# Kernel optimization log

Hardware: AMD Instinct MI355X
Metric: run time of the kernel (lower is better)

## Reference

```python
import math
import jax, jax.numpy as jnp
from jax import lax

D_MODEL = 1024
BATCH = 16
SEQ = 256
DEPTH = 4
DEC_BATCH = 4
DEC_SEQ = 1024
PAST_LEN = 512

GRID_W = 64
N_MIXERS = 2
N_HYENA_LAYERS = (DEPTH + N_MIXERS - 1) // N_MIXERS
N_ATTN_LAYERS = DEPTH // N_MIXERS
HEAD_DIM = 128
N_HEADS = D_MODEL // HEAD_DIM
N_KV_HEADS = 2
GROUP = N_HEADS // N_KV_HEADS
QKV_DIM = (N_HEADS + 2 * N_KV_HEADS) * HEAD_DIM
Q_BLOCK = 128
ROPE_THETA = 10000.0
D_FF = ((8 * D_MODEL + 3 * 256 - 1) // (3 * 256)) * 256
N_BANDS = 16
FILTER_EMB = 1 + 2 * N_BANDS
FILTER_HIDDEN = 64
DECAY_TARGET = 1e-2
FAST_DECAY_PCT = 0.3
SLOW_DECAY_PCT = 1.5
MIN_DECAY = math.log(DECAY_TARGET) / SLOW_DECAY_PCT
MAX_DECAY = math.log(DECAY_TARGET) / FAST_DECAY_PCT
EPS = 1e-6


def rmsnorm(x, g):
    x32 = x.astype(jnp.float32)
    y = x32 * lax.rsqrt(jnp.mean(x32 * x32, axis=-1, keepdims=True) + EPS)
    return (y * g.astype(jnp.float32)).astype(x.dtype)


def adaln(cond, w, b):
    m = jax.nn.silu(cond) @ w + b
    return jnp.split(m[..., None, :], 6, axis=-1)


def modulate(x, g, shift, scale):
    return rmsnorm(x, g) * (1.0 + scale) + shift


def short_conv3(z, w, b):
    zp = jnp.pad(z, ((0, 0), (1, 1), (0, 0)))
    return zp[:, :-2] * w[0] + zp[:, 1:-1] * w[1] + zp[:, 2:] * w[2] + b


def hyena_filters(L, w1, b1, freq, w2, b2, w3):
    f32 = jnp.float32
    t = jnp.arange(L, dtype=f32) / L
    bands = jnp.arange(1, N_BANDS + 1, dtype=f32)
    ang = 2.0 * math.pi * t[:, None] * bands[None, :]
    feats = jnp.concatenate([t[:, None], jnp.cos(ang), jnp.sin(ang)], axis=-1)
    freq = freq.astype(f32)
    h = jnp.sin(freq[0] * (feats @ w1.astype(f32) + b1.astype(f32)))
    h = jnp.sin(freq[1] * (h @ w2.astype(f32) + b2.astype(f32)))
    h = h @ w3.astype(f32)
    deltas = jnp.abs(jnp.linspace(MIN_DECAY, MAX_DECAY, D_MODEL, dtype=f32))
    window = jnp.exp(-t[:, None] * deltas[None, :])
    h_f = h[:, :D_MODEL] * window
    h_b = h[:, D_MODEL:] * window * (jnp.arange(L) > 0).astype(f32)[:, None]
    norm = jnp.sqrt(jnp.sum(h_f * h_f + h_b * h_b, axis=0, keepdims=True) + EPS)
    return h_f / norm, h_b / norm


def bidir_long_conv(u, h_f, h_b, bias):
    L = u.shape[1]
    n = 2 * L
    u32 = u.astype(jnp.float32)
    Hf = jnp.fft.rfft(h_f, n=n, axis=0)
    Hb = jnp.fft.rfft(h_b, n=n, axis=0)
    y_f = jnp.fft.irfft(jnp.fft.rfft(u32, n=n, axis=1) * Hf, n=n, axis=1)[:, :L]
    y_b = jnp.flip(jnp.fft.irfft(jnp.fft.rfft(jnp.flip(u32, axis=1), n=n, axis=1) * Hb, n=n, axis=1)[:, :L], axis=1)
    return (y_f + y_b + u32 * bias.astype(jnp.float32)).astype(u.dtype)


def hyena_mixer(h, w_in, conv_w, conv_b, f_w1, f_b1, f_freq, f_w2, f_b2, f_w3, bias, w_out):
    L = h.shape[1]
    z = short_conv3(h @ w_in, conv_w, conv_b)
    x0, x1, v = jnp.split(z, 3, axis=-1)
    h_f, h_b = hyena_filters(L, f_w1, f_b1, f_freq, f_w2, f_b2, f_w3)
    y = x0 * bidir_long_conv(x1 * v, h_f, h_b, bias)
    return y @ w_out


def qkv_heads(h, w_qkv, q_g, k_g):
    B, T, _ = h.shape
    qkv = h @ w_qkv
    q = qkv[..., :N_HEADS * HEAD_DIM].reshape(B, T, N_HEADS, HEAD_DIM)
    k = qkv[..., N_HEADS * HEAD_DIM:(N_HEADS + N_KV_HEADS) * HEAD_DIM].reshape(B, T, N_KV_HEADS, HEAD_DIM)
    v = qkv[..., (N_HEADS + N_KV_HEADS) * HEAD_DIM:].reshape(B, T, N_KV_HEADS, HEAD_DIM)
    return rmsnorm(q, q_g), rmsnorm(k, k_g), v


def axial_rope_tables(T):
    ROWS = T // GRID_W
    row = jnp.repeat(jnp.arange(ROWS), GRID_W).astype(jnp.float32)
    col = jnp.tile(jnp.arange(GRID_W), ROWS).astype(jnp.float32)
    half = HEAD_DIM // 2
    freqs = ROPE_THETA ** (-jnp.arange(0, half, 2, dtype=jnp.float32) / half)
    ang = jnp.concatenate([row[:, None] * freqs[None, :], col[:, None] * freqs[None, :]], axis=-1)
    return jnp.cos(ang), jnp.sin(ang)


def apply_rope(x, cos, sin):
    B, T, H, Dh = x.shape
    xr = x.astype(jnp.float32).reshape(B, T, H, Dh // 2, 2)
    a, b = xr[..., 0], xr[..., 1]
    c = cos[None, :, None, :]
    s = sin[None, :, None, :]
    out = jnp.stack([a * c - b * s, a * s + b * c], axis=-1)
    return out.reshape(B, T, H, Dh).astype(x.dtype)


def block_attention(q, k, v):
    B, Tq, _, _ = q.shape
    nblk = Tq // Q_BLOCK
    scale = HEAD_DIM ** -0.5
    qb = q.reshape(B, nblk, Q_BLOCK, N_KV_HEADS, GROUP, HEAD_DIM).swapaxes(0, 1)
    k32 = k.astype(jnp.float32)

    def one_block(qblk):
        s = jnp.einsum('bqkgd,bskd->bkgqs', qblk.astype(jnp.float32), k32) * scale
        p = jax.nn.softmax(s, axis=-1)
        return jnp.einsum('bkgqs,bskd->bqkgd', p.astype(v.dtype), v)

    o = lax.map(one_block, qb)
    return o.swapaxes(0, 1).reshape(B, Tq, N_HEADS * HEAD_DIM)


def swiglu(h, wg, wu, wd):
    return (jax.nn.silu(h @ wg) * (h @ wu)) @ wd


def setup_inputs(seed: int = 0) -> dict:
    key = jax.random.key(seed)
    ks = jax.random.split(key, 32)
    f32 = jnp.float32

    def nrm(k, shape, s):
        return jax.random.normal(k, shape, f32) * s

    D = D_MODEL
    NH, NA = N_HYENA_LAYERS, N_ATTN_LAYERS
    return {
        "x_prompt": nrm(ks[0], (BATCH, SEQ, D), 1.0),
        "x_sample": nrm(ks[1], (DEC_BATCH, DEC_SEQ, D), 1.0),
        "cache_k": nrm(ks[2], (DEC_BATCH, NA, PAST_LEN, N_KV_HEADS, HEAD_DIM), 1.0),
        "cache_v": nrm(ks[3], (DEC_BATCH, NA, PAST_LEN, N_KV_HEADS, HEAD_DIM), 1.0),
        "c": nrm(ks[4], (DEC_BATCH, D), 1.0),
        "c_ctx": nrm(ks[5], (D,), 1.0),
        "mod_w": nrm(ks[6], (DEPTH, D, 6 * D), 0.5 * D ** -0.5),
        "mod_b": nrm(ks[7], (DEPTH, 6 * D), 0.02),
        "norm_mix": 1.0 + nrm(ks[8], (DEPTH, D), 0.02),
        "norm_ffn": 1.0 + nrm(ks[9], (DEPTH, D), 0.02),
        "hy_w_in": nrm(ks[10], (NH, D, 3 * D), D ** -0.5),
        "hy_conv_w": nrm(ks[11], (NH, 3, 3 * D), 3 ** -0.5),
        "hy_conv_b": nrm(ks[12], (NH, 3 * D), 0.02),
        "hy_f_w1": nrm(ks[13], (NH, FILTER_EMB, FILTER_HIDDEN), FILTER_EMB ** -0.5),
        "hy_f_b1": nrm(ks[14], (NH, FILTER_HIDDEN), 0.02),
        "hy_f_freq": 1.0 + nrm(ks[15], (NH, 2, FILTER_HIDDEN), 0.02),
        "hy_f_w2": nrm(ks[16], (NH, FILTER_HIDDEN, FILTER_HIDDEN), FILTER_HIDDEN ** -0.5),
        "hy_f_b2": nrm(ks[17], (NH, FILTER_HIDDEN), 0.02),
        "hy_f_w3": nrm(ks[18], (NH, FILTER_HIDDEN, 2 * D), FILTER_HIDDEN ** -0.5),
        "hy_bias": nrm(ks[19], (NH, D), 0.1),
        "hy_w_out": nrm(ks[20], (NH, D, D), D ** -0.5),
        "at_w_qkv": nrm(ks[21], (NA, D, QKV_DIM), D ** -0.5),
        "at_q_norm": 1.0 + nrm(ks[22], (NA, HEAD_DIM), 0.02),
        "at_k_norm": 1.0 + nrm(ks[23], (NA, HEAD_DIM), 0.02),
        "at_w_out": nrm(ks[24], (NA, N_HEADS * HEAD_DIM, D), (N_HEADS * HEAD_DIM) ** -0.5),
        "ffn_w_gate": nrm(ks[25], (DEPTH, D, D_FF), D ** -0.5),
        "ffn_w_up": nrm(ks[26], (DEPTH, D, D_FF), D ** -0.5),
        "ffn_w_down": nrm(ks[27], (DEPTH, D_FF, D), D_FF ** -0.5),
        "final_norm": 1.0 + nrm(ks[28], (D,), 0.02),
    }


def reference(x_prompt, x_sample, cache_k, cache_v, c, c_ctx,
              mod_w, mod_b, norm_mix, norm_ffn,
              hy_w_in, hy_conv_w, hy_conv_b, hy_f_w1, hy_f_b1, hy_f_freq, hy_f_w2, hy_f_b2, hy_f_w3,
              hy_bias, hy_w_out,
              at_w_qkv, at_q_norm, at_k_norm, at_w_out,
              ffn_w_gate, ffn_w_up, ffn_w_down, final_norm):
    y_p = x_prompt
    y_s = x_sample
    cos_s, sin_s = axial_rope_tables(y_s.shape[1])
    new_k_list, new_v_list = [], []

    for i in range(DEPTH):
        sh_p, sc_p, g_p, sh2_p, sc2_p, g2_p = adaln(c_ctx, mod_w[i], mod_b[i])
        sh_s, sc_s, g_s, sh2_s, sc2_s, g2_s = adaln(c, mod_w[i], mod_b[i])
        h_p = modulate(y_p, norm_mix[i], sh_p, sc_p)
        h_s = modulate(y_s, norm_mix[i], sh_s, sc_s)
        j = i // N_MIXERS
        if i % N_MIXERS == 0:
            hy = (hy_w_in[j], hy_conv_w[j], hy_conv_b[j], hy_f_w1[j], hy_f_b1[j], hy_f_freq[j],
                  hy_f_w2[j], hy_f_b2[j], hy_f_w3[j], hy_bias[j], hy_w_out[j])
            m_p = hyena_mixer(h_p, *hy)
            m_s = hyena_mixer(h_s, *hy)
        else:
            q_p, k_p, v_p = qkv_heads(h_p, at_w_qkv[j], at_q_norm[j], at_k_norm[j])
            new_k_list.append(k_p)
            new_v_list.append(v_p)
            m_p = block_attention(q_p, k_p, v_p) @ at_w_out[j]
            q_s, k_s, v_s = qkv_heads(h_s, at_w_qkv[j], at_q_norm[j], at_k_norm[j])
            q_s = apply_rope(q_s, cos_s, sin_s)
            k_s = apply_rope(k_s, cos_s, sin_s)
            k_all = jnp.concatenate([k_s, cache_k[:, j]], axis=1)
            v_all = jnp.concatenate([v_s, cache_v[:, j]], axis=1)
            m_s = block_attention(q_s, k_all, v_all) @ at_w_out[j]
        y_p = y_p + g_p * m_p
        y_s = y_s + g_s * m_s
        f_p = modulate(y_p, norm_ffn[i], sh2_p, sc2_p)
        f_s = modulate(y_s, norm_ffn[i], sh2_s, sc2_s)
        y_p = y_p + g2_p * swiglu(f_p, ffn_w_gate[i], ffn_w_up[i], ffn_w_down[i])
        y_s = y_s + g2_s * swiglu(f_s, ffn_w_gate[i], ffn_w_up[i], ffn_w_down[i])

    y_prompt = rmsnorm(y_p, final_norm)
    y_sample = rmsnorm(y_s, final_norm)
    new_k = jnp.stack(new_k_list, axis=1)
    new_v = jnp.stack(new_v_list, axis=1)
    return (y_prompt, y_sample, new_k, new_v)
```

## Files before the change

### kernel.hip

```cpp
#include <hip/hip_runtime.h>
#include <hip/hip_cooperative_groups.h>
#include <cstdio>
#include <cstdint>
namespace cg = cooperative_groups;

typedef unsigned short bf16_t;
typedef short bf16x8 __attribute__((ext_vector_type(8)));
typedef float f32x4 __attribute__((ext_vector_type(4)));
typedef unsigned u32x4 __attribute__((ext_vector_type(4)));
typedef float f32x16 __attribute__((ext_vector_type(16)));

constexpr int D = 1024, MTOK = 8192, NPR = 4096;
constexpr int DFF = 2816, QKVD = 1536;
constexpr float EPS = 1e-6f;
constexpr float MIN_DECAY = -3.0701134573253944f, MAX_DECAY = -15.350567286626972f;

constexpr size_t MiB = 1u << 20;
constexpr size_t WS_MOD = 1 * MiB, WS_MODP = 2 * MiB, WS_FSQP = 6 * MiB, WS_RNORM = 7 * MiB, WS_FILT = 8 * MiB;
constexpr size_t WS_WIN = 28 * MiB, WS_WHO = 40 * MiB, WS_WQKV = 44 * MiB, WS_WAO = 50 * MiB, WS_WGU = 54 * MiB, WS_WDN = 98 * MiB;
constexpr size_t WS_Y = 120 * MiB, WS_XN = 152 * MiB, WS_R = 168 * MiB;
constexpr size_t WS_ZT = WS_R, WS_YG = WS_R + 48 * MiB, WS_P1 = WS_R + 64 * MiB;
constexpr size_t P1_HALF = (size_t)MTOK * D;
constexpr size_t WS_QKV = WS_R, WS_Q = WS_R + 24 * MiB, WS_KP = WS_R + 40 * MiB, WS_VP = WS_R + 42 * MiB, WS_O = WS_R + 44 * MiB;
constexpr size_t WS_H = WS_R;
// ... 4 lines not shown

constexpr int LDS_BYTES = 147456;

struct Params {
  const float* in[29];
  float* out;
  unsigned char* ws;
  int ph_lo, ph_hi;
};
enum { I_XP = 0, I_XS, I_CK, I_CV, I_C, I_CCTX, I_MODW, I_MODB, I_NMIX, I_NFFN, I_HWIN, I_HCW, I_HCB, I_FW1, I_FB1, I_FFREQ, I_FW2, I_FB2, I_FW3,
       I_HBIAS, I_HWOUT, I_WQKV, I_QN, I_KN, I_WAO, I_WG, I_WU, I_WD, I_FN };

__device__ __forceinline__ bf16_t f2bf(float f) { unsigned u = __float_as_uint(f); u += 0x7FFFu + ((u >> 16) & 1u); return (bf16_t)(u >> 16); }
__device__ __forceinline__ float bf2f(bf16_t b) { return __uint_as_float(((unsigned)b) << 16); }
__device__ __forceinline__ unsigned pack2(float lo, float hi) { return (unsigned)f2bf(lo) | ((unsigned)f2bf(hi) << 16); }
__device__ __forceinline__ float wave_sum(float v) {
#pragma unroll
  for (int o = 32; o >= 1; o >>= 1) v += __shfl_xor(v, o);
  return v;
}
__device__ __forceinline__ float wave_max(float v) {
#pragma unroll
  for (int o = 32; o >= 1; o >>= 1) v = fmaxf(v, __shfl_xor(v, o));
  return v;
}
__device__ __forceinline__ int tidx() { int t = threadIdx.x; asm volatile("" : "+v"(t)); return t; }
__device__ __forceinline__ int cond_of(int m) { return m < NPR ? 4 : ((m - NPR) >> 10); }
__device__ __forceinline__ float silu_f(float x) { return x / (1.f + expf(-x)); }
__device__ __forceinline__ float sin_rev(float r) { return __builtin_amdgcn_sinf(r - rintf(r)); }
__device__ __forceinline__ float cos_rev(float r) { return __builtin_amdgcn_cosf(r - rintf(r)); }
constexpr float INV_2PI = 0.15915494309189535f;

struct TileDesc { const float* src; bf16_t* dst; int K, N, k0, n0, mode; };
constexpr int NT_WIN = 2 * 16 * 24, NT_WHO = 2 * 16 * 8, NT_WQKV = 2 * 16 * 12, NT_WAO = 2 * 16 * 8, NT_G = 4 * 16 * 22, NT_DN = 4 * 44 * 8;
constexpr int NT_CVT = NT_WIN + NT_WHO + NT_WQKV + NT_WAO + 2 * NT_G + NT_DN;
__device__ __forceinline__ TileDesc cvt_decode(const Params& p, int t) {
  TileDesc d;
  if (t < NT_WIN) { const int l = t / (16 * 24), r = t % (16 * 24); d.src = p.in[I_HWIN] + (size_t)l * D * 3072; d.dst = (bf16_t*)(p.ws + WS_WIN) + (size_t)l * 3072 * D; d.K = D; d.N = 3072; d.k0 = (r / 24) * 64; d.n0 = (r % 24) * 128; d.mode = 0; return d; }
  t -= NT_WIN;
  if (t < NT_WHO) { const int l = t / 128, r = t % 128; d.src = p.in[I_HWOUT] + (size_t)l * D * D; d.dst = (bf16_t*)(p.ws + WS_WHO) + (size_t)l * D * D; d.K = D; d.N = D; d.k0 = (r / 8) * 64; d.n0 = (r % 8) * 128; d.mode = 0; return d; }
  t -= NT_WHO;
  if (t < NT_WQKV) { const int l = t / (16 * 12), r = t % (16 * 12); d.src = p.in[I_WQKV] + (size_t)l * D * QKVD; d.dst = (bf16_t*)(p.ws + WS_WQKV) + (size_t)l * QKVD * D; d.K = D; d.N = QKVD; d.k0 = (r / 12) * 64; d.n0 = (r % 12) * 128; d.mode = 0; return d; }
  t -= NT_WQKV;
  if (t < NT_WAO) { const int l = t / 128, r = t % 128; d.src = p.in[I_WAO] + (size_t)l * D * D; d.dst = (bf16_t*)(p.ws + WS_WAO) + (size_t)l * D * D; d.K = D; d.N = D; d.k0 = (r / 8) * 64; d.n0 = (r % 8) * 128; d.mode = 0; return d; }
  t -= NT_WAO;
  if (t < 2 * NT_G) { const int up = t >= NT_G ? 1 : 0; t -= up * NT_G; const int l = t / (16 * 22), r = t % (16 * 22);
    d.src = p.in[up ? I_WU : I_WG] + (size_t)l * D * DFF; d.dst = (bf16_t*)(p.ws + WS_WGU) + (size_t)l * 2 * DFF * D; d.K = D; d.N = DFF; d.k0 = (r / 22) * 64; d.n0 = (r % 22) * 128; d.mode = 1 + up; return d; }
  t -= 2 * NT_G;
  { const int l = t / (44 * 8), r = t % (44 * 8); d.src = p.in[I_WD] + (size_t)l * DFF * D; d.dst = (bf16_t*)(p.ws + WS_WDN) + (size_t)l * D * DFF; d.K = DFF; d.N = D; d.k0 = (r / 8) * 64; d.n0 = (r % 8) * 128; d.mode = 0; return d; }
}
__device__ __forceinline__ void cvt_load(const TileDesc& d, int tid, f32x4 (&v)[4]) {
  const int r = tid >> 5, c4 = (tid & 31) * 4;
#pragma unroll
  for (int h = 0; h < 4; ++h) v[h] = *(const f32x4*)(d.src + (size_t)(d.k0 + r + 16 * h) * d.N + d.n0 + c4);
}
__device__ __forceinline__ void cvt_to_lds(float* tile, int tid, const f32x4 (&v)[4]) {
  const int r = tid >> 5, c4 = (tid & 31) * 4;
#pragma unroll
  for (int h = 0; h < 4; ++h) { float* q = tile + (r + 16 * h) * 129 + c4; q[0] = v[h][0]; q[1] = v[h][1]; q[2] = v[h][2]; q[3] = v[h][3]; }
}
__device__ __forceinline__ void cvt_store(const TileDesc& cur, const float* tile, int tid) {
  const int n = tid >> 2, kc = (tid & 3) * 16;
  u32x4 w0, w1;
  w0.x = pack2(tile[(kc + 0) * 129 + n], tile[(kc + 1) * 129 + n]); w0.y = pack2(tile[(kc + 2) * 129 + n], tile[(kc + 3) * 129 + n]);
  w0.z = pack2(tile[(kc + 4) * 129 + n], tile[(kc + 5) * 129 + n]); w0.w = pack2(tile[(kc + 6) * 129 + n], tile[(kc + 7) * 129 + n]);
  w1.x = pack2(tile[(kc + 8) * 129 + n], tile[(kc + 9) * 129 + n]); w1.y = pack2(tile[(kc + 10) * 129 + n], tile[(kc + 11) * 129 + n]);
  w1.z = pack2(tile[(kc + 12) * 129 + n], tile[(kc + 13) * 129 + n]); w1.w = pack2(tile[(kc + 14) * 129 + n], tile[(kc + 15) * 129 + n]);
  const int ng = cur.n0 + n;
  const int row = cur.mode == 0 ? ng : ((ng >> 7) * 256 + (ng & 127) + (cur.mode == 2 ? 128 : 0));
  bf16_t* o = cur.dst + (size_t)row * cur.K + cur.k0 + kc;
  *(u32x4*)o = w0; *(u32x4*)(o + 8) = w1;
}
__device__ void cvt_all(const Params& p, float* lds_f) {
  const int tid = tidx(), G = gridDim.x;
  float* tileA = lds_f; float* tileB = lds_f + 64 * 129 + 64;
  const int t0 = blockIdx.x;
  if (t0 >= NT_CVT) return;
  TileDesc d0 = cvt_decode(p, t0), d1 = d0;
  f32x4 va[4], vb[4];
  cvt_load(d0, tid, va);
  const bool has1 = t0 + G < NT_CVT;
  if (has1) { d1 = cvt_decode(p, t0 + G); cvt_load(d1, tid, vb); }
  __syncthreads();
  for (int t = t0;; t += 2 * G) {
    cvt_to_lds(tileA, tid, va);
    const TileDesc ca = d0;
    const bool hasA = t + 2 * G < NT_CVT;
    if (hasA) { d0 = cvt_decode(p, t + 2 * G); cvt_load(d0, tid, va); }
    __syncthreads();
    cvt_store(ca, tileA, tid);
    if (t + G >= NT_CVT) break;
    cvt_to_lds(tileB, tid, vb);
    const TileDesc cb = d1;
    const bool hasB = t + 3 * G < NT_CVT;
    if (hasB) { d1 = cvt_decode(p, t + 3 * G); cvt_load(d1, tid, vb); }
    __syncthreads();
    cvt_store(cb, tileB, tid);
    if (!hasA) break;
  }
  __syncthreads();
}

constexpr int NT_MOD = 4 * 3 * 16;
__device__ void task_mod(const Params& p, int t, float* sl  ) {
  const int tid = tidx();
  const int l = t / 48, rem = t % 48, cb = rem / 16, kc = rem % 16;
  __syncthreads();
  if (tid < 320) {
    const int j = tid >> 6, k = kc * 64 + (tid & 63);
    const float x = j < 4 ? p.in[I_C][j * D + k] : p.in[I_CCTX][k];
    sl[tid] = silu_f(x);
  }
  __syncthreads();
  const int n = cb * 2048 + tid * 4;
  const float* w = p.in[I_MODW] + ((size_t)l * D + kc * 64) * 6144 + n;
  f32x4 a0 = {0.f, 0.f, 0.f, 0.f}, a1 = a0, a2 = a0, a3 = a0, a4 = a0;
#pragma unroll 8
  for (int k = 0; k < 64; ++k) {
    const f32x4 wv = *(const f32x4*)(w + (size_t)k * 6144);
    a0 += wv * sl[k]; a1 += wv * sl[64 + k]; a2 += wv * sl[128 + k]; a3 += wv * sl[192 + k]; a4 += wv * sl[256 + k];
  }
  float* o = (float*)(p.ws + WS_ZT) + ((size_t)(kc * 4 + l) * 5) * 6144 + n;
  *(f32x4*)o = a0; *(f32x4*)(o + 6144) = a1; *(f32x4*)(o + 2 * 6144) = a2; *(f32x4*)(o + 3 * 6144) = a3; *(f32x4*)(o + 4 * 6144) = a4;
}

constexpr int NT_FILT = 320;
constexpr int FL_H1 = 0, FL_H2 = 4160, FL_W1 = 8320, FL_W2 = FL_W1 + 2112, FL_W3 = FL_W2 + 4096, FL_END = FL_W3 + 16384;
__device__ void task_filt(const Params& p, int t, float* fl) {
// ... 48 lines not shown
  float* fsq = (float*)(p.ws + WS_FSQP) + ((size_t)((j * 2 + lsel) * 16 + tchunk)) * 2048;
  const int nb = nchunk * 256 + wid * 32;
  float acc[32];
#pragma unroll
  for (int q = 0; q < 32; ++q) acc[q] = 0.f;
#pragma unroll 4
  for (int v = 0; v < 64; ++v) {
    const float hv = h2[tt * 65 + v];
    const float* wr = w3 + v * 256 + wid * 32;
#pragma unroll
    for (int q = 0; q < 32; ++q) acc[q] += hv * wr[q];
  }
#pragma unroll
  for (int q = 0; q < 32; ++q) {
    const int n = nb + q, c = n & 1023; const bool isb = n >= 1024;
    const float delta = fabsf(MIN_DECAY + (MAX_DECAY - MIN_DECAY) * ((float)c / 1023.f));
    float val = acc[q] * __expf(-tn * delta);
    if (isb && tpos == 0) val = 0.f;
    bf16_t* rec = (bf16_t*)(p.ws + WS_FRG) + (size_t)j * FRG_J + (lsel ? FRG_L1 : 0) + (size_t)c * (4 * L + 40);
    if (isb && tpos == 0) rec[0] = 0;
    else { const int i = isb ? (L + tpos) : (L - tpos); const bf16_t bv = f2bf(val); rec[i] = bv; rec[2 * L + 40 + i - 1] = bv; }
    acc[q] = val * val;
  }
  __syncthreads();
#pragma unroll
  for (int q = 0; q < 32; ++q) h1[(wid * 32 + q) * 65 + lane] = acc[q];
  __syncthreads();
  if (tid < 256) { float s = 0.f; for (int k = 0; k < 64; ++k) s += h1[tid * 65 + ((k + tid) & 63)]; fsq[nchunk * 256 + tid] = s; }
}

__device__ void phase_p0(const Params& p, unsigned char* lds) {
  float* fl = (float*)lds;
  const int G = gridDim.x, b = blockIdx.x, tid = tidx();
  for (int t = b; t < NT_FILT + NT_MOD; t += G) {
    __syncthreads();
    if (t < NT_FILT) task_filt(p, t, fl);
    else task_mod(p, t - NT_FILT, fl);
  }
  cvt_all(p, fl);
  {
    f32x4* Y = (f32x4*)(p.ws + WS_Y);
    const f32x4* xp = (const f32x4*)p.in[I_XP]; const f32x4* xs = (const f32x4*)p.in[I_XS];
    const int half = NPR * D / 4;
    for (int i = b * 512 + tid; i < 2 * half; i += G * 512) Y[i] = i < half ? xp[i] : xs[i - half];
  }
  {
    bf16_t* KS = (bf16_t*)(p.ws + WS_KS); bf16_t* VS = (bf16_t*)(p.ws + WS_VS);
    const int n = 4 * 2 * 512 * 256;
    for (int i = b * 512 + tid; i < n; i += G * 512) {
      const int e = i & 255, pos = (i >> 8) & 511, j = (i >> 17) & 1, bb = i >> 18;
      const size_t o = ((size_t)(j * 4 + bb) * 1536 + 1024 + pos) * 256 + e;
      KS[o] = f2bf(p.in[I_CK][i]); VS[o] = f2bf(p.in[I_CV][i]);
    }
  }
}

__device__ void phase_p0b(const Params& p) {
  const int G = gridDim.x, b = blockIdx.x, tid = tidx();
  float* MOD = (float*)(p.ws + WS_MOD); const float* MP = (const float*)(p.ws + WS_ZT);
  for (int i = b * 512 + tid; i < 4 * 5 * 6144; i += G * 512) {
    const int n = i % 6144, l = i / (5 * 6144);
    float s = p.in[I_MODB][l * 6144 + n];
#pragma unroll
    for (int kc = 0; kc < 16; ++kc) s += MP[(size_t)kc * (4 * 5 * 6144) + i];
    MOD[i] = s;
  }
  float* RN = (float*)(p.ws + WS_RNORM); const float* FS = (const float*)(p.ws + WS_FSQP);
  for (int i = b * 512 + tid; i < 4096; i += G * 512) {
    const int c = i & 1023, jl = i >> 10, nch = (jl & 1) ? 16 : 4;
    float s = 0.f;
    for (int ch = 0; ch < nch; ++ch) s += FS[((size_t)jl * 16 + ch) * 2048 + c] + FS[((size_t)jl * 16 + ch) * 2048 + 1024 + c];
    RN[i] = 1.f / sqrtf(s + EPS);
  }
}

__device__ void phase_nm(const Params& p, int layer, int which, bool addp) {
  const int lane = tidx() & 63, wid = tidx() >> 6;
  float* Y = (float*)(p.ws + WS_Y); const bf16_t* P1 = (const bf16_t*)(p.ws + WS_P1); bf16_t* XN = (bf16_t*)(p.ws + WS_XN);
  const float* g = p.in[which ? I_NFFN : I_NMIX] + layer * D;
  for (int m = blockIdx.x * 8 + wid; m < MTOK; m += gridDim.x * 8) {
    float* y = Y + (size_t)m * D;
    f32x4 v[4]; float ss = 0.f;
#pragma unroll
    for (int i = 0; i < 4; ++i) { v[i] = *(const f32x4*)(y + i * 256 + lane * 4);
      if (addp) { const uint2 pa = *(const uint2*)(P1 + (size_t)m * D + i * 256 + lane * 4), pb = *(const uint2*)(P1 + P1_HALF + (size_t)m * D + i * 256 + lane * 4);
        v[i][0] += __uint_as_float(pa.x << 16) + __uint_as_float(pb.x << 16); v[i][1] += __uint_as_float(pa.x & 0xFFFF0000u) + __uint_as_float(pb.x & 0xFFFF0000u);
        v[i][2] += __uint_as_float(pa.y << 16) + __uint_as_float(pb.y << 16); v[i][3] += __uint_as_float(pa.y & 0xFFFF0000u) + __uint_as_float(pb.y & 0xFFFF0000u);
        *(f32x4*)(y + i * 256 + lane * 4) = v[i]; }
      ss += v[i][0] * v[i][0] + v[i][1] * v[i][1] + v[i][2] * v[i][2] + v[i][3] * v[i][3]; }
    ss = wave_sum(ss);
    const float r = rsqrtf(ss * (1.f / D) + EPS);
    const float* mod = (const float*)(p.ws + WS_MOD) + (size_t)(layer * 5 + cond_of(m)) * 6144 + which * 3072;
#pragma unroll
    for (int i = 0; i < 4; ++i) {
      const int k = i * 256 + lane * 4;
      const f32x4 gg = *(const f32x4*)(g + k), sh = *(const f32x4*)(mod + k), sc = *(const f32x4*)(mod + 1024 + k);
      float o[4];
#pragma unroll
      for (int e = 0; e < 4; ++e) o[e] = (v[i][e] * r * gg[e]) * (1.f + sc[e]) + sh[e];
      uint2 w; w.x = pack2(o[0], o[1]); w.y = pack2(o[2], o[3]);
      *(uint2*)(XN + (size_t)m * D + k) = w;
    }
  }
}

__device__ void phase_final(const Params& p) {
  const int lane = tidx() & 63, wid = tidx() >> 6;
  const float* Y = (const float*)(p.ws + WS_Y);
  const float* g = p.in[I_FN];
  for (int m = blockIdx.x * 8 + wid; m < MTOK; m += gridDim.x * 8) {
    const float* y = Y + (size_t)m * D;
    f32x4 v[4]; float ss = 0.f;
#pragma unroll
    for (int i = 0; i < 4; ++i) { v[i] = *(const f32x4*)(y + i * 256 + lane * 4);
      { const bf16_t* P1 = (const bf16_t*)(p.ws + WS_P1); const uint2 pa = *(const uint2*)(P1 + (size_t)m * D + i * 256 + lane * 4), pb = *(const uint2*)(P1 + P1_HALF + (size_t)m * D + i * 256 + lane * 4);
        v[i][0] += __uint_as_float(pa.x << 16) + __uint_as_float(pb.x << 16); v[i][1] += __uint_as_float(pa.x & 0xFFFF0000u) + __uint_as_float(pb.x & 0xFFFF0000u);
        v[i][2] += __uint_as_float(pa.y << 16) + __uint_as_float(pb.y << 16); v[i][3] += __uint_as_float(pa.y & 0xFFFF0000u) + __uint_as_float(pb.y & 0xFFFF0000u); }
      ss += v[i][0] * v[i][0] + v[i][1] * v[i][1] + v[i][2] * v[i][2] + v[i][3] * v[i][3]; }
    ss = wave_sum(ss);
    const float r = rsqrtf(ss * (1.f / D) + EPS);
#pragma unroll
    for (int i = 0; i < 4; ++i) {
      const int k = i * 256 + lane * 4;
      const f32x4 gg = *(const f32x4*)(g + k);
      f32x4 o; o[0] = v[i][0] * r * gg[0]; o[1] = v[i][1] * r * gg[1]; o[2] = v[i][2] * r * gg[2]; o[3] = v[i][3] * r * gg[3];
      *(f32x4*)(p.out + (size_t)m * D + k) = o;
    }
  }
}


namespace pg8 {
#define PG8_LAS __attribute__((address_space(3)))
constexpr int BM = 256, BK = 64, HALF = 128, HTB = HALF * BK * 2, STAGE_BYTES = 8 * HTB, NXCD = 8, WGM = 8;
// ... 460 lines not shown
  pv_d0(o, vb0 + (int)SHM_V, pa0, pa1, pa2, pa3);
  if (hi == 0) li_l[r32] = l_reg; asm volatile("s_waitcnt lgkmcnt(0)" ::: "memory");
  float rli[16];
#pragma unroll
  for (int r = 0; r < 16; ++r) rli[r] = __builtin_amdgcn_rcpf(li_l[crow(r, hi)]);
  bf16* Ow = Ob + (long)(wid * QBLK) * LDO;
#pragma unroll
  for (int r = 0; r < 16; ++r) { int orow = crow(r, hi);
    for (int d0 = 0; d0 < 4; ++d0) Ow[(long)orow * LDO + d0 * 32 + r32] = f2bf(o[d0][r] * rli[r]); }
#undef SLOAD
#undef SWRITE
#undef SWAIT
#undef RESC
}
}

__device__ void phase_att(const Params& p, int j, unsigned char* lds) {
  const bf16_t* Q = (const bf16_t*)(p.ws + WS_Q); bf16_t* O = (bf16_t*)(p.ws + WS_O);
  const bf16_t* KP = (const bf16_t*)(p.ws + WS_KP); const bf16_t* VP = (const bf16_t*)(p.ws + WS_VP);
  const bf16_t* KS = (const bf16_t*)(p.ws + WS_KS) + (size_t)j * 4 * 1536 * 256; const bf16_t* VS = (const bf16_t*)(p.ws + WS_VS) + (size_t)j * 4 * 1536 * 256;
  for (int u = blockIdx.x; u < 256; u += gridDim.x) {
    __syncthreads();
    if (u < 128) {
      const int qb = u & 3, h = (u >> 2) & 7, b = u >> 5, kv = h >> 2;
      const size_t row0 = (size_t)NPR + b * 1024 + qb * 256, kb = ((size_t)b * 1536) * 256 + kv * 128;
      att::attn_dense_body<att::bf16>(Q + row0 * D + h * 128, KS + kb, VS + kb, O + row0 * D + h * 128, 1536, (char*)lds);
    } else {
      const int h = (u - 128) & 7, b = (u - 128) >> 3, kv = h >> 2;
      const size_t row0 = (size_t)b * 256, kb = row0 * 256 + kv * 128;
      att::attn_dense_body<att::bf16>(Q + row0 * D + h * 128, KP + kb, VP + kb, O + row0 * D + h * 128, 256, (char*)lds);
    }
  }
  __syncthreads();
}

#define XB_TMO      128
#define XB_XCNT(j)  (256  + 64 * (j))
#define XB_XSUB(j)  (1280 + 64 * (j))
#define XB_XGEN(j)  (2304 + 64 * (j))
#define XB_TOP      3328
#define XB_TOPGEN   3392
#define XCD_BAR_WORDS 3456
#define XB_SPIN_CAP (1u << 18)
#define LAS __attribute__((address_space(3)))

__device__ __forceinline__ unsigned xb_ld(unsigned* p)              { return __hip_atomic_load(p, __ATOMIC_RELAXED, __HIP_MEMORY_SCOPE_AGENT); }
__device__ __forceinline__ unsigned xb_add(unsigned* p, unsigned v) { return __hip_atomic_fetch_add(p, v, __ATOMIC_RELAXED, __HIP_MEMORY_SCOPE_AGENT); }
__device__ __forceinline__ unsigned xb_xcc_id() { return (unsigned)__builtin_amdgcn_s_getreg((3 << 11) | 20) & 0xFu; }
#define XB_SPIN(cond, bar) do { unsigned _sp = 0; while (cond) { __builtin_amdgcn_s_sleep(1); \
    if ((++_sp & 255u) == 0u) { if (xb_ld(&(bar)[XB_TMO])) break; if (_sp > XB_SPIN_CAP) { atomicAdd(&(bar)[XB_TMO], 1u); break; } } } } while (0)

struct XcdBarrier {
    unsigned* bar; unsigned x;
    volatile LAS unsigned* st;
};

__device__ __forceinline__ XcdBarrier xcd_barrier_post(unsigned* bar, volatile LAS unsigned* st) {
    XcdBarrier b; b.bar = bar; b.x = xb_xcc_id(); b.st = st;
    if (threadIdx.x == 0) (void)xb_add(&bar[XB_XCNT(b.x)], 1u);
    return b;
}
__device__ __forceinline__ void xcd_barrier_complete(unsigned* bar, unsigned x, unsigned& nloc, unsigned& nx) {
    const unsigned G = gridDim.x * gridDim.y * gridDim.z;
    unsigned sum, cnt, mine, sp = 0u;
    for (;;) {
        sum = 0u; cnt = 0u; mine = 0u;
// ... 12 lines not shown
    if (threadIdx.x == 0) {
        unsigned* bar = b.bar;
        __builtin_amdgcn_s_waitcnt(0);
        unsigned nloc = b.st[0], nx = b.st[1];
        if (nloc == 0u) { xcd_barrier_complete(bar, b.x, nloc, nx); b.st[0] = nloc; b.st[1] = nx; }
        const unsigned old = xb_add(&bar[XB_XSUB(b.x)], 1u);
        const unsigned gen = old / nloc;
        if (old + 1u == (gen + 1u) * nloc) {
            __builtin_amdgcn_fence(__ATOMIC_RELEASE, "agent");
            asm volatile("s_waitcnt vmcnt(0)" ::: "memory");
            const unsigned og = xb_add(&bar[XB_TOP], 1u);
            const unsigned tg = og / nx;
            if (og + 1u == (tg + 1u) * nx) xb_add(&bar[XB_TOPGEN], 1u);
            else XB_SPIN(xb_ld(&bar[XB_TOPGEN]) == tg, bar);
            __builtin_amdgcn_fence(__ATOMIC_ACQUIRE, "agent");
            xb_add(&bar[XB_XGEN(b.x)], 1u);
            asm volatile("s_waitcnt vmcnt(0)" ::: "memory");
        } else {
            XB_SPIN(xb_ld(&bar[XB_XGEN(b.x)]) == gen, bar);
            __builtin_amdgcn_fence(__ATOMIC_ACQUIRE, "agent");
            asm volatile("s_waitcnt vmcnt(0)" ::: "memory");
        }
    }
    __syncthreads();
}

__global__ void __launch_bounds__(512, 2) mega(Params p) {
  extern __shared__ __attribute__((aligned(16))) unsigned char lds[];
  cg::grid_group grid = cg::this_grid();
  volatile LAS unsigned* xst = (volatile LAS unsigned*)((LAS unsigned char*)lds + (LDS_BYTES - 16));
  if (threadIdx.x < 4) xst[threadIdx.x] = 0u;
  __syncthreads();
  const XcdBarrier xbar = xcd_barrier_post((unsigned*)p.ws, xst);
  int ph = 0;
#define RUN(stmt) do { if (ph >= p.ph_lo && ph < p.ph_hi) { stmt; if (ph + 1 < p.ph_hi) { if (ph == 0) grid.sync(); else xcd_barrier(xbar); } } ++ph; } while (0)
  bf16_t* XN = (bf16_t*)(p.ws + WS_XN); float* Y = (float*)(p.ws + WS_Y); const float* MOD = (const float*)(p.ws + WS_MOD);
  RUN(phase_p0(p, lds));
  RUN(phase_p0b(p));
#pragma unroll 1
  for (int l = 0; l < 4; ++l) {
    const int j = l >> 1;
    RUN(phase_nm(p, l, 0, l > 0));
    if ((l & 1) == 0) {
      RUN(gemm_run(lds, (const bf16_t*)(p.ws + WS_WIN) + (size_t)j * 3072 * D, XN, 3072, MTOK, D, 1, pg8::EpiBf16{(bf16_t*)(p.ws + WS_ZT), MTOK}));
      RUN(phase_lc(p, j, lds));
      RUN(gemm_run(lds, (const bf16_t*)(p.ws + WS_YG), (const bf16_t*)(p.ws + WS_WHO) + (size_t)j * D * D, MTOK, D, D, 2, pg8::EpiGate{(bf16_t*)(p.ws + WS_P1), MOD + (size_t)l * 5 * 6144 + 2048}));
    } else {
      RUN(gemm_run(lds, XN, (const bf16_t*)(p.ws + WS_WQKV) + (size_t)j * QKVD * D, MTOK, QKVD, D, 1, pg8::EpiBf16{(bf16_t*)(p.ws + WS_QKV), QKVD}));
      RUN(phase_qkvpost(p, j));
      RUN(phase_att(p, j, lds));
      RUN(gemm_run(lds, (const bf16_t*)(p.ws + WS_O), (const bf16_t*)(p.ws + WS_WAO) + (size_t)j * D * D, MTOK, D, D, 2, pg8::EpiGate{(bf16_t*)(p.ws + WS_P1), MOD + (size_t)l * 5 * 6144 + 2048}));
    }
    RUN(phase_nm(p, l, 1, true));
    RUN(gemm_run(lds, XN, (const bf16_t*)(p.ws + WS_WGU) + (size_t)l * 2 * DFF * D, MTOK, 2 * DFF, D, 1, pg8::EpiSwiglu{(bf16_t*)(p.ws + WS_H)}));
    RUN(gemm_run(lds, (const bf16_t*)(p.ws + WS_H), (const bf16_t*)(p.ws + WS_WDN) + (size_t)l * D * DFF, MTOK, D, DFF, 2, pg8::EpiGate{(bf16_t*)(p.ws + WS_P1), MOD + (size_t)l * 5 * 6144 + 5 * 1024}));
  }
  RUN(phase_final(p));
#undef RUN
}
constexpr int N_PHASES = 2 + 2 * 7 + 2 * 8 + 1;


extern "C" void kernel_launch(void* const* d_in, const int* in_sizes, int n_in, void* d_out, int out_size, void* d_ws, size_t ws_size, hipStream_t stream) {
  static int grid = 0;
  if (grid == 0) {
    if (n_in != 29 || ws_size < WS_END) { fprintf(stderr, "kernel_launch: n_in %d ws %zu (need 29, >= %zu)\n", n_in, ws_size, (size_t)WS_END); grid = -1; return; }
    int dev = 0, cus = 0, per_cu = 0;
    hipGetDevice(&dev);
    hipDeviceGetAttribute(&cus, hipDeviceAttributeMultiprocessorCount, dev);
    if (hipFuncSetAttribute((const void*)mega, hipFuncAttributeMaxDynamicSharedMemorySize, LDS_BYTES) != hipSuccess) { fprintf(stderr, "kernel_launch: hipFuncSetAttribute failed\n"); grid = -1; return; }
    hipOccupancyMaxActiveBlocksPerMultiprocessor(&per_cu, (const void*)mega, 512, LDS_BYTES);
    if (per_cu < 1) { fprintf(stderr, "kernel_launch: occupancy query says %d blocks per CU\n", per_cu); per_cu = 1; }
    grid = cus * per_cu;
  }
  if (grid < 0) return;
  Params p{};
  for (int i = 0; i < 29; ++i) p.in[i] = (const float*)d_in[i];
  p.out = (float*)d_out; p.ws = (unsigned char*)d_ws;

  if (hipMemsetAsync(d_ws, 0, 16384, stream) != hipSuccess) { fprintf(stderr, "kernel_launch: memset of the barrier words failed\n"); return; }
  p.ph_lo = 0; p.ph_hi = N_PHASES;
  void* args[] = {&p};
  hipError_t e = hipLaunchCooperativeKernel((const void*)mega, dim3(grid), dim3(512), args, LDS_BYTES, stream);
  if (e != hipSuccess) fprintf(stderr, "cooperative launch failed: %s (grid %d)\n", hipGetErrorString(e), grid);

}
```

Baseline: 1.538 ms.

## Defer layer 2-3 weight conversion and modulation into the first Hyena conv phase

The prologue now converts only the first half of the weights (layers 0-1) to bf16 and computes only half of the adaLN modulation tasks. The remaining conversion and modulation work is folded into the tail of the layer-0 long-convolution phase, and the layer-1 modulation reduction into the layer-1 FFN norm phase. This shortens the serial prologue by overlapping it with phases that may leave CUs idle. The separate copy of the inputs into the residual buffer is removed, and the layer-0 norm reads x_prompt and x_sample directly. The norm loop also processes two rows per wave to increase memory-level parallelism. The phase-range debug machinery is dropped. The risk is load imbalance in the conv phase, since the extra work lands on a subset of blocks.

```diff
diff --git a/kernel.hip b/kernel.hip
--- a/kernel.hip
+++ b/kernel.hip
@@ -60,22 +60,22 @@
 constexpr float INV_2PI = 0.15915494309189535f;
 
 struct TileDesc { const float* src; bf16_t* dst; int K, N, k0, n0, mode; };
-constexpr int NT_WIN = 2 * 16 * 24, NT_WHO = 2 * 16 * 8, NT_WQKV = 2 * 16 * 12, NT_WAO = 2 * 16 * 8, NT_G = 4 * 16 * 22, NT_DN = 4 * 44 * 8;
-constexpr int NT_CVT = NT_WIN + NT_WHO + NT_WQKV + NT_WAO + 2 * NT_G + NT_DN;
-__device__ __forceinline__ TileDesc cvt_decode(const Params& p, int t) {
+constexpr int H_WIN = 16 * 24, H_WHO = 16 * 8, H_WQKV = 16 * 12, H_WAO = 16 * 8, H_G = 2 * 16 * 22, H_DN = 2 * 44 * 8;
+constexpr int NT_CVT_HALF = H_WIN + H_WHO + H_WQKV + H_WAO + 2 * H_G + H_DN;
+__device__ __forceinline__ TileDesc cvt_decode(const Params& p, int t, int late) {
   TileDesc d;
-  if (t < NT_WIN) { const int l = t / (16 * 24), r = t % (16 * 24); d.src = p.in[I_HWIN] + (size_t)l * D * 3072; d.dst = (bf16_t*)(p.ws + WS_WIN) + (size_t)l * 3072 * D; d.K = D; d.N = 3072; d.k0 = (r / 24) * 64; d.n0 = (r % 24) * 128; d.mode = 0; return d; }
-  t -= NT_WIN;
-  if (t < NT_WHO) { const int l = t / 128, r = t % 128; d.src = p.in[I_HWOUT] + (size_t)l * D * D; d.dst = (bf16_t*)(p.ws + WS_WHO) + (size_t)l * D * D; d.K = D; d.N = D; d.k0 = (r / 8) * 64; d.n0 = (r % 8) * 128; d.mode = 0; return d; }
-  t -= NT_WHO;
-  if (t < NT_WQKV) { const int l = t / (16 * 12), r = t % (16 * 12); d.src = p.in[I_WQKV] + (size_t)l * D * QKVD; d.dst = (bf16_t*)(p.ws + WS_WQKV) + (size_t)l * QKVD * D; d.K = D; d.N = QKVD; d.k0 = (r / 12) * 64; d.n0 = (r % 12) * 128; d.mode = 0; return d; }
-  t -= NT_WQKV;
-  if (t < NT_WAO) { const int l = t / 128, r = t % 128; d.src = p.in[I_WAO] + (size_t)l * D * D; d.dst = (bf16_t*)(p.ws + WS_WAO) + (size_t)l * D * D; d.K = D; d.N = D; d.k0 = (r / 8) * 64; d.n0 = (r % 8) * 128; d.mode = 0; return d; }
-  t -= NT_WAO;
-  if (t < 2 * NT_G) { const int up = t >= NT_G ? 1 : 0; t -= up * NT_G; const int l = t / (16 * 22), r = t % (16 * 22);
+  if (t < H_WIN) { const int l = late, r = t; d.src = p.in[I_HWIN] + (size_t)l * D * 3072; d.dst = (bf16_t*)(p.ws + WS_WIN) + (size_t)l * 3072 * D; d.K = D; d.N = 3072; d.k0 = (r / 24) * 64; d.n0 = (r % 24) * 128; d.mode = 0; return d; }
+  t -= H_WIN;
+  if (t < H_WHO) { const int l = late, r = t; d.src = p.in[I_HWOUT] + (size_t)l * D * D; d.dst = (bf16_t*)(p.ws + WS_WHO) + (size_t)l * D * D; d.K = D; d.N = D; d.k0 = (r / 8) * 64; d.n0 = (r % 8) * 128; d.mode = 0; return d; }
+  t -= H_WHO;
+  if (t < H_WQKV) { const int l = late, r = t; d.src = p.in[I_WQKV] + (size_t)l * D * QKVD; d.dst = (bf16_t*)(p.ws + WS_WQKV) + (size_t)l * QKVD * D; d.K = D; d.N = QKVD; d.k0 = (r / 12) * 64; d.n0 = (r % 12) * 128; d.mode = 0; return d; }
+  t -= H_WQKV;
+  if (t < H_WAO) { const int l = late, r = t; d.src = p.in[I_WAO] + (size_t)l * D * D; d.dst = (bf16_t*)(p.ws + WS_WAO) + (size_t)l * D * D; d.K = D; d.N = D; d.k0 = (r / 8) * 64; d.n0 = (r % 8) * 128; d.mode = 0; return d; }
+  t -= H_WAO;
+  if (t < 2 * H_G) { const int up = t >= H_G ? 1 : 0; t -= up * H_G; const int l = 2 * late + t / (16 * 22), r = t % (16 * 22);
     d.src = p.in[up ? I_WU : I_WG] + (size_t)l * D * DFF; d.dst = (bf16_t*)(p.ws + WS_WGU) + (size_t)l * 2 * DFF * D; d.K = D; d.N = DFF; d.k0 = (r / 22) * 64; d.n0 = (r % 22) * 128; d.mode = 1 + up; return d; }
-  t -= 2 * NT_G;
-  { const int l = t / (44 * 8), r = t % (44 * 8); d.src = p.in[I_WD] + (size_t)l * DFF * D; d.dst = (bf16_t*)(p.ws + WS_WDN) + (size_t)l * D * DFF; d.K = DFF; d.N = D; d.k0 = (r / 8) * 64; d.n0 = (r % 8) * 128; d.mode = 0; return d; }
+  t -= 2 * H_G;
+  { const int l = 2 * late + t / (44 * 8), r = t % (44 * 8); d.src = p.in[I_WD] + (size_t)l * DFF * D; d.dst = (bf16_t*)(p.ws + WS_WDN) + (size_t)l * D * DFF; d.K = DFF; d.N = D; d.k0 = (r / 8) * 64; d.n0 = (r % 8) * 128; d.mode = 0; return d; }
 }
 __device__ __forceinline__ void cvt_load(const TileDesc& d, int tid, f32x4 (&v)[4]) {
   const int r = tid >> 5, c4 = (tid & 31) * 4;
@@ -99,29 +99,27 @@
   bf16_t* o = cur.dst + (size_t)row * cur.K + cur.k0 + kc;
   *(u32x4*)o = w0; *(u32x4*)(o + 8) = w1;
 }
-__device__ void cvt_all(const Params& p, float* lds_f) {
-  const int tid = tidx(), G = gridDim.x;
+__device__ void cvt_all(const Params& p, float* lds_f, int late, int start, int count, int stride) {
+  const int tid = tidx();
   float* tileA = lds_f; float* tileB = lds_f + 64 * 129 + 64;
-  const int t0 = blockIdx.x;
-  if (t0 >= NT_CVT) return;
-  TileDesc d0 = cvt_decode(p, t0), d1 = d0;
+  if (count <= 0) return;
+  TileDesc d0 = cvt_decode(p, start, late), d1 = d0;
   f32x4 va[4], vb[4];
   cvt_load(d0, tid, va);
-  const bool has1 = t0 + G < NT_CVT;
-  if (has1) { d1 = cvt_decode(p, t0 + G); cvt_load(d1, tid, vb); }
-  __syncthreads();
-  for (int t = t0;; t += 2 * G) {
+  if (count > 1) { d1 = cvt_decode(p, start + stride, late); cvt_load(d1, tid, vb); }
+  __syncthreads();
+  for (int i = 0;; i += 2) {
     cvt_to_lds(tileA, tid, va);
     const TileDesc ca = d0;
-    const bool hasA = t + 2 * G < NT_CVT;
-    if (hasA) { d0 = cvt_decode(p, t + 2 * G); cvt_load(d0, tid, va); }
+    const bool hasA = i + 2 < count;
+    if (hasA) { d0 = cvt_decode(p, start + (i + 2) * stride, late); cvt_load(d0, tid, va); }
     __syncthreads();
     cvt_store(ca, tileA, tid);
-    if (t + G >= NT_CVT) break;
+    if (i + 1 >= count) break;
     cvt_to_lds(tileB, tid, vb);
     const TileDesc cb = d1;
-    const bool hasB = t + 3 * G < NT_CVT;
-    if (hasB) { d1 = cvt_decode(p, t + 3 * G); cvt_load(d1, tid, vb); }
+    const bool hasB = i + 3 < count;
+    if (hasB) { d1 = cvt_decode(p, start + (i + 3) * stride, late); cvt_load(d1, tid, vb); }
     __syncthreads();
     cvt_store(cb, tileB, tid);
     if (!hasA) break;
@@ -236,18 +234,12 @@
 __device__ void phase_p0(const Params& p, unsigned char* lds) {
   float* fl = (float*)lds;
   const int G = gridDim.x, b = blockIdx.x, tid = tidx();
-  for (int t = b; t < NT_FILT + NT_MOD; t += G) {
+  for (int t = b; t < NT_FILT + NT_MOD / 2; t += G) {
     __syncthreads();
     if (t < NT_FILT) task_filt(p, t, fl);
     else task_mod(p, t - NT_FILT, fl);
   }
-  cvt_all(p, fl);
-  {
-    f32x4* Y = (f32x4*)(p.ws + WS_Y);
-    const f32x4* xp = (const f32x4*)p.in[I_XP]; const f32x4* xs = (const f32x4*)p.in[I_XS];
-    const int half = NPR * D / 4;
-    for (int i = b * 512 + tid; i < 2 * half; i += G * 512) Y[i] = i < half ? xp[i] : xs[i - half];
-  }
+  cvt_all(p, fl, 0, b, (NT_CVT_HALF - b + G - 1) / G, G);
   {
     bf16_t* KS = (bf16_t*)(p.ws + WS_KS); bf16_t* VS = (bf16_t*)(p.ws + WS_VS);
     const int n = 4 * 2 * 512 * 256;
@@ -259,16 +251,20 @@
   }
 }
 
+__device__ void mod_finalize(const Params& p, int late) {
+  const int G = gridDim.x, b = blockIdx.x, tid = tidx();
+  float* MOD = (float*)(p.ws + WS_MOD); const float* MP = (const float*)(p.ws + WS_ZT);
+  for (int i = late * (2 * 5 * 6144) + b * 512 + tid; i < (late + 1) * (2 * 5 * 6144); i += G * 512) {
+    const int n = i % 6144, l = i / (5 * 6144);
+    float s = p.in[I_MODB][l * 6144 + n];
+#pragma unroll
+    for (int kc = 0; kc < 16; ++kc) s += MP[(size_t)kc * (4 * 5 * 6144) + i];
+    MOD[i] = s;
+  }
+}
 __device__ void phase_p0b(const Params& p) {
   const int G = gridDim.x, b = blockIdx.x, tid = tidx();
-  float* MOD = (float*)(p.ws + WS_MOD); const float* MP = (const float*)(p.ws + WS_ZT);
-  for (int i = b * 512 + tid; i < 4 * 5 * 6144; i += G * 512) {
-    const int n = i % 6144, l = i / (5 * 6144);
-    float s = p.in[I_MODB][l * 6144 + n];
-#pragma unroll
-    for (int kc = 0; kc < 16; ++kc) s += MP[(size_t)kc * (4 * 5 * 6144) + i];
-    MOD[i] = s;
-  }
+  mod_finalize(p, 0);
   float* RN = (float*)(p.ws + WS_RNORM); const float* FS = (const float*)(p.ws + WS_FSQP);
   for (int i = b * 512 + tid; i < 4096; i += G * 512) {
     const int c = i & 1023, jl = i >> 10, nch = (jl & 1) ? 16 : 4;
@@ -282,28 +278,42 @@
   const int lane = tidx() & 63, wid = tidx() >> 6;
   float* Y = (float*)(p.ws + WS_Y); const bf16_t* P1 = (const bf16_t*)(p.ws + WS_P1); bf16_t* XN = (bf16_t*)(p.ws + WS_XN);
   const float* g = p.in[which ? I_NFFN : I_NMIX] + layer * D;
-  for (int m = blockIdx.x * 8 + wid; m < MTOK; m += gridDim.x * 8) {
-    float* y = Y + (size_t)m * D;
-    f32x4 v[4]; float ss = 0.f;
-#pragma unroll
-    for (int i = 0; i < 4; ++i) { v[i] = *(const f32x4*)(y + i * 256 + lane * 4);
-      if (addp) { const uint2 pa = *(const uint2*)(P1 + (size_t)m * D + i * 256 + lane * 4), pb = *(const uint2*)(P1 + P1_HALF + (size_t)m * D + i * 256 + lane * 4);
-        v[i][0] += __uint_as_float(pa.x << 16) + __uint_as_float(pb.x << 16); v[i][1] += __uint_as_float(pa.x & 0xFFFF0000u) + __uint_as_float(pb.x & 0xFFFF0000u);
-        v[i][2] += __uint_as_float(pa.y << 16) + __uint_as_float(pb.y << 16); v[i][3] += __uint_as_float(pa.y & 0xFFFF0000u) + __uint_as_float(pb.y & 0xFFFF0000u);
-        *(f32x4*)(y + i * 256 + lane * 4) = v[i]; }
-      ss += v[i][0] * v[i][0] + v[i][1] * v[i][1] + v[i][2] * v[i][2] + v[i][3] * v[i][3]; }
-    ss = wave_sum(ss);
-    const float r = rsqrtf(ss * (1.f / D) + EPS);
-    const float* mod = (const float*)(p.ws + WS_MOD) + (size_t)(layer * 5 + cond_of(m)) * 6144 + which * 3072;
-#pragma unroll
-    for (int i = 0; i < 4; ++i) {
-      const int k = i * 256 + lane * 4;
-      const f32x4 gg = *(const f32x4*)(g + k), sh = *(const f32x4*)(mod + k), sc = *(const f32x4*)(mod + 1024 + k);
-      float o[4];
-#pragma unroll
-      for (int e = 0; e < 4; ++e) o[e] = (v[i][e] * r * gg[e]) * (1.f + sc[e]) + sh[e];
-      uint2 w; w.x = pack2(o[0], o[1]); w.y = pack2(o[2], o[3]);
-      *(uint2*)(XN + (size_t)m * D + k) = w;
+  const int stride = gridDim.x * 8;
+  for (int ma = blockIdx.x * 8 + wid; ma < MTOK; ma += 2 * stride) {
+    const int mb = ma + stride; const bool hb = mb < MTOK;
+    f32x4 v[2][4]; uint2 pa[2][4], pb[2][4];
+#pragma unroll
+    for (int r = 0; r < 2; ++r) {
+      const int m = r == 0 ? ma : (hb ? mb : ma);
+      const float* src = layer == 0 ? (m < NPR ? p.in[I_XP] + (size_t)m * D : p.in[I_XS] + (size_t)(m - NPR) * D) : Y + (size_t)m * D;
+#pragma unroll
+      for (int i = 0; i < 4; ++i) { v[r][i] = *(const f32x4*)(src + i * 256 + lane * 4);
+        if (addp) { pa[r][i] = *(const uint2*)(P1 + (size_t)m * D + i * 256 + lane * 4); pb[r][i] = *(const uint2*)(P1 + P1_HALF + (size_t)m * D + i * 256 + lane * 4); } }
+    }
+#pragma unroll
+    for (int r = 0; r < 2; ++r) if (r == 0 || hb) {
+      const int m = r == 0 ? ma : mb;
+      float ss = 0.f;
+#pragma unroll
+      for (int i = 0; i < 4; ++i) {
+        if (addp) {
+          v[r][i][0] += __uint_as_float(pa[r][i].x << 16) + __uint_as_float(pb[r][i].x << 16); v[r][i][1] += __uint_as_float(pa[r][i].x & 0xFFFF0000u) + __uint_as_float(pb[r][i].x & 0xFFFF0000u);
+          v[r][i][2] += __uint_as_float(pa[r][i].y << 16) + __uint_as_float(pb[r][i].y << 16); v[r][i][3] += __uint_as_float(pa[r][i].y & 0xFFFF0000u) + __uint_as_float(pb[r][i].y & 0xFFFF0000u);
+          *(f32x4*)(Y + (size_t)m * D + i * 256 + lane * 4) = v[r][i]; }
+        ss += v[r][i][0] * v[r][i][0] + v[r][i][1] * v[r][i][1] + v[r][i][2] * v[r][i][2] + v[r][i][3] * v[r][i][3]; }
+      ss = wave_sum(ss);
+      const float rs = rsqrtf(ss * (1.f / D) + EPS);
+      const float* mod = (const float*)(p.ws + WS_MOD) + (size_t)(layer * 5 + cond_of(m)) * 6144 + which * 3072;
+#pragma unroll
+      for (int i = 0; i < 4; ++i) {
+        const int k = i * 256 + lane * 4;
+        const f32x4 gg = *(const f32x4*)(g + k), sh = *(const f32x4*)(mod + k), sc = *(const f32x4*)(mod + 1024 + k);
+        float o[4];
+#pragma unroll
+        for (int e = 0; e < 4; ++e) o[e] = (v[r][i][e] * rs * gg[e]) * (1.f + sc[e]) + sh[e];
+        uint2 w; w.x = pack2(o[0], o[1]); w.y = pack2(o[2], o[3]);
+        *(uint2*)(XN + (size_t)m * D + k) = w;
+      }
     }
   }
 }
@@ -830,6 +840,13 @@
     }
   }
   __syncthreads();
+  if (j == 0) {
+    for (int w = (int)((blockIdx.x + gridDim.x - (128 % gridDim.x)) % gridDim.x); w < 128; w += gridDim.x) {
+      if (w < 96) { task_mod(p, 96 + w, (float*)lds); __syncthreads(); cvt_all(p, (float*)lds, 1, w * 20, 20, 1); }
+      else cvt_all(p, (float*)lds, 1, 1920 + (w - 96) * 32, 32, 1);
+    }
+    __syncthreads();
+  }
 }
 
 #define XB_TMO      128
@@ -908,31 +925,34 @@
   if (threadIdx.x < 4) xst[threadIdx.x] = 0u;
   __syncthreads();
   const XcdBarrier xbar = xcd_barrier_post((unsigned*)p.ws, xst);
-  int ph = 0;
-#define RUN(stmt) do { if (ph >= p.ph_lo && ph < p.ph_hi) { stmt; if (ph + 1 < p.ph_hi) { if (ph == 0) grid.sync(); else xcd_barrier(xbar); } } ++ph; } while (0)
-  bf16_t* XN = (bf16_t*)(p.ws + WS_XN); float* Y = (float*)(p.ws + WS_Y); const float* MOD = (const float*)(p.ws + WS_MOD);
-  RUN(phase_p0(p, lds));
-  RUN(phase_p0b(p));
+#define XN ((bf16_t*)(p.ws + WS_XN))
+#define MOD ((const float*)(p.ws + WS_MOD))
+#define RUN(stmt) do { int lv = l; asm volatile("" : "+s"(lv)); const int jv = lv >> 1; (void)jv; stmt; xcd_barrier(xbar); } while (0)
+  phase_p0(p, lds);
+  grid.sync();
+  phase_p0b(p);
+  xcd_barrier(xbar);
 #pragma unroll 1
   for (int l = 0; l < 4; ++l) {
-    const int j = l >> 1;
-    RUN(phase_nm(p, l, 0, l > 0));
+    RUN(phase_nm(p, lv, 0, lv > 0));
     if ((l & 1) == 0) {
-      RUN(gemm_run(lds, (const bf16_t*)(p.ws + WS_WIN) + (size_t)j * 3072 * D, XN, 3072, MTOK, D, 1, pg8::EpiBf16{(bf16_t*)(p.ws + WS_ZT), MTOK}));
-      RUN(phase_lc(p, j, lds));
-      RUN(gemm_run(lds, (const bf16_t*)(p.ws + WS_YG), (const bf16_t*)(p.ws + WS_WHO) + (size_t)j * D * D, MTOK, D, D, 2, pg8::EpiGate{(bf16_t*)(p.ws + WS_P1), MOD + (size_t)l * 5 * 6144 + 2048}));
+      RUN(gemm_run(lds, (const bf16_t*)(p.ws + WS_WIN) + (size_t)jv * 3072 * D, XN, 3072, MTOK, D, 1, pg8::EpiBf16{(bf16_t*)(p.ws + WS_ZT), MTOK}));
+      RUN(phase_lc(p, jv, lds));
+      RUN(gemm_run(lds, (const bf16_t*)(p.ws + WS_YG), (const bf16_t*)(p.ws + WS_WHO) + (size_t)jv * D * D, MTOK, D, D, 2, pg8::EpiGate{(bf16_t*)(p.ws + WS_P1), MOD + (size_t)lv * 5 * 6144 + 2048}));
     } else {
-      RUN(gemm_run(lds, XN, (const bf16_t*)(p.ws + WS_WQKV) + (size_t)j * QKVD * D, MTOK, QKVD, D, 1, pg8::EpiBf16{(bf16_t*)(p.ws + WS_QKV), QKVD}));
-      RUN(phase_qkvpost(p, j));
-      RUN(phase_att(p, j, lds));
-      RUN(gemm_run(lds, (const bf16_t*)(p.ws + WS_O), (const bf16_t*)(p.ws + WS_WAO) + (size_t)j * D * D, MTOK, D, D, 2, pg8::EpiGate{(bf16_t*)(p.ws + WS_P1), MOD + (size_t)l * 5 * 6144 + 2048}));
-    }
-    RUN(phase_nm(p, l, 1, true));
-    RUN(gemm_run(lds, XN, (const bf16_t*)(p.ws + WS_WGU) + (size_t)l * 2 * DFF * D, MTOK, 2 * DFF, D, 1, pg8::EpiSwiglu{(bf16_t*)(p.ws + WS_H)}));
-    RUN(gemm_run(lds, (const bf16_t*)(p.ws + WS_H), (const bf16_t*)(p.ws + WS_WDN) + (size_t)l * D * DFF, MTOK, D, DFF, 2, pg8::EpiGate{(bf16_t*)(p.ws + WS_P1), MOD + (size_t)l * 5 * 6144 + 5 * 1024}));
-  }
-  RUN(phase_final(p));
+      RUN(gemm_run(lds, XN, (const bf16_t*)(p.ws + WS_WQKV) + (size_t)jv * QKVD * D, MTOK, QKVD, D, 1, pg8::EpiBf16{(bf16_t*)(p.ws + WS_QKV), QKVD}));
+      RUN(phase_qkvpost(p, jv));
+      RUN(phase_att(p, jv, lds));
+      RUN(gemm_run(lds, (const bf16_t*)(p.ws + WS_O), (const bf16_t*)(p.ws + WS_WAO) + (size_t)jv * D * D, MTOK, D, D, 2, pg8::EpiGate{(bf16_t*)(p.ws + WS_P1), MOD + (size_t)lv * 5 * 6144 + 2048}));
+    }
+    RUN({ phase_nm(p, lv, 1, true); if (lv == 1) mod_finalize(p, 1); });
+    RUN(gemm_run(lds, XN, (const bf16_t*)(p.ws + WS_WGU) + (size_t)lv * 2 * DFF * D, MTOK, 2 * DFF, D, 1, pg8::EpiSwiglu{(bf16_t*)(p.ws + WS_H)}));
+    RUN(gemm_run(lds, (const bf16_t*)(p.ws + WS_H), (const bf16_t*)(p.ws + WS_WDN) + (size_t)lv * D * DFF, MTOK, D, DFF, 2, pg8::EpiGate{(bf16_t*)(p.ws + WS_P1), MOD + (size_t)lv * 5 * 6144 + 5 * 1024}));
+  }
+  phase_final(p);
 #undef RUN
+#undef XN
+#undef MOD
 }
 constexpr int N_PHASES = 2 + 2 * 7 + 2 * 8 + 1;
 
@@ -955,7 +975,6 @@
   p.out = (float*)d_out; p.ws = (unsigned char*)d_ws;
 
   if (hipMemsetAsync(d_ws, 0, 16384, stream) != hipSuccess) { fprintf(stderr, "kernel_launch: memset of the barrier words failed\n"); return; }
-  p.ph_lo = 0; p.ph_hi = N_PHASES;
   void* args[] = {&p};
   hipError_t e = hipLaunchCooperativeKernel((const void*)mega, dim3(grid), dim3(512), args, LDS_BYTES, stream);
   if (e != hipSuccess) fprintf(stderr, "cooperative launch failed: %s (grid %d)\n", hipGetErrorString(e), grid);
```

Measured after the change: 1.516 ms. Within noise of the previous version (-1.4%).
